# Optimization experiments

Measured on AMD Instinct MI355X. Metric: run time of the kernel, lower is better.

The kernel has to match this reference:

```python
import math
import jax, jax.numpy as jnp
from jax import lax

D_MODEL = 1024
BATCH = 2
SEQ = 16384
DEPTH = 2
DEC_BATCH = 16
DEC_SEQ = 2048

HEAD_DIM = 64
N_EVEN = (DEPTH + 1) // 2
N_ODD = DEPTH // 2
DA_HEADS = 4
DA_VDIM = 2 * HEAD_DIM
DA_QK = DA_HEADS * 2 * HEAD_DIM
DA_V = DA_HEADS * DA_VDIM
HY_CH = D_MODEL // 2
HY_ORDER = 2
HY_BANDS = 8
HY_EMB = 1 + 2 * HY_BANDS
HY_HIDDEN = 64
HY_FAST_DECAY = 0.3
HY_SLOW_DECAY = 1.5
HY_TARGET = 1e-2
EVEN_IN = 2 * DA_QK + DA_V + 3 * HY_CH
EVEN_OUT = DA_V + HY_CH
NA_HEADS = 8
GRID_W = 64
NA_ROWS_MAX = 8
NA_COLS = 16
NA_W = NA_HEADS * HEAD_DIM
WG_HEADS = 8
WG_KV_HEADS = 2
WG_WINDOW = 128
WG_BLOCK = 128
WG_Q = WG_HEADS * HEAD_DIM
WG_KV = WG_KV_HEADS * HEAD_DIM
ODD_IN = 3 * NA_W + WG_Q + 2 * WG_KV
ODD_OUT = NA_W + WG_Q
T5_BUCKETS = 32
T5_MAX_DIST = 128
T5_HEADS = 8
N_MEM = 256
MEM_HEADS = 4
MEM_W = MEM_HEADS * HEAD_DIM
D_FF = 4 * D_MODEL
Q_BLOCK = 128
EPS = 1e-6
NEG_INF = -1e30


def rms_f32(x, g):
    xf = x.astype(jnp.float32)
    return xf * lax.rsqrt(jnp.mean(xf * xf, axis=-1, keepdims=True) + EPS) * g.astype(jnp.float32)


def rmsnorm(x, g):
    return rms_f32(x, g).astype(x.dtype)


def t5_bucket(rel):
    half = T5_BUCKETS // 2
    exact = half // 2
    n = jnp.abs(rel)
    nf = jnp.maximum(n, 1).astype(jnp.float32)
    large = exact + (jnp.log(nf / exact) / math.log(T5_MAX_DIST / exact) * (half - exact)).astype(jnp.int32)
    large = jnp.minimum(large, half - 1)
    return jnp.where(rel > 0, half, 0) + jnp.where(n < exact, n, large)


def lambda_init(layer):
    return 0.8 - 0.6 * math.exp(-0.3 * layer)


def diff_attention(q, k, v, lam, q_gain, k_gain, sub_gain, t5_table, lam_init):
    B, L = q.shape[:2]
    nb = L // Q_BLOCK
    q = rms_f32(q, q_gain) * (HEAD_DIM ** -0.5)
    k = rms_f32(k, k_gain)
    v = v.astype(jnp.float32)
    lf = lam.astype(jnp.float32)
    lam_val = jnp.exp(jnp.sum(lf[0] * lf[1])) - jnp.exp(jnp.sum(lf[2] * lf[3])) + lam_init
    qb = jnp.moveaxis(q.reshape(B, nb, Q_BLOCK, DA_HEADS, 2, HEAD_DIM), 1, 0)
    kpos = jnp.arange(L, dtype=jnp.int32)
    table = t5_table.astype(jnp.float32)

    def block(args):
        i, qi = args
        qpos = i * Q_BLOCK + jnp.arange(Q_BLOCK, dtype=jnp.int32)
        bias = table[t5_bucket(kpos[None, :] - qpos[:, None])]
        bias = jnp.transpose(bias, (2, 0, 1)).reshape(DA_HEADS, 2, Q_BLOCK, L)
        s = jnp.einsum('bqhmd,bkhmd->bhmqk', qi, k) + bias[None]
        p = jax.nn.softmax(s, axis=-1)
        a = p[:, :, 0] - lam_val * p[:, :, 1]
        return jnp.einsum('bhqk,bkhd->bqhd', a, v)

    o = lax.map(block, (jnp.arange(nb, dtype=jnp.int32), qb))
    o = jnp.moveaxis(o, 0, 1).reshape(B, L, DA_HEADS, DA_VDIM)
    o = rms_f32(o, sub_gain) * (1.0 - lam_init)
    return o.reshape(B, L, DA_V)


def hyena_filters(L, w1, b1, freq, w2, b2, w3):
    t_idx = jnp.arange(L, dtype=jnp.float32)
    t01 = t_idx / max(L - 1, 1)
    w = 2.0 * math.pi * t_idx / L
    f = jnp.linspace(1e-4, HY_BANDS - 1, HY_BANDS, dtype=jnp.float32)
    ang = w[:, None] * f[None, :]
    z = jnp.concatenate([t01[:, None], jnp.cos(ang), -jnp.sin(ang)], axis=-1)
    fr = freq.astype(jnp.float32)
    h = jnp.sin(fr[0] * (z @ w1.astype(jnp.float32) + b1.astype(jnp.float32)))
    h = jnp.sin(fr[1] * (h @ w2.astype(jnp.float32) + b2.astype(jnp.float32)))
    h = (h @ w3.astype(jnp.float32)).reshape(L, HY_ORDER, 2, HY_CH)
    min_decay = math.log(HY_TARGET) / HY_SLOW_DECAY
    max_decay = math.log(HY_TARGET) / HY_FAST_DECAY
    deltas = jnp.abs(jnp.linspace(min_decay, max_decay, HY_CH, dtype=jnp.float32))
    h = h * jnp.exp(-t01[:, None] * deltas[None, :])[:, None, None, :]
    fwd, bwd = h[:, :, 0], h[:, :, 1]
    k2 = jnp.concatenate([fwd, jnp.zeros((1, HY_ORDER, HY_CH), jnp.float32), bwd[1:][::-1]], axis=0)
    k2 = k2 / jnp.sum(jnp.abs(k2), axis=0, keepdims=True)
    return jnp.fft.rfft(k2, n=2 * L, axis=0)


def hyena_mixer(u, conv_w, conv_b, skip, kf):
    L = u.shape[1]
    up = jnp.pad(u, ((0, 0), (1, 1), (0, 0)))
    uc = up[:, :-2] * conv_w[0] + up[:, 1:-1] * conv_w[1] + up[:, 2:] * conv_w[2] + conv_b
    v, x1, x2 = jnp.split(uc.astype(jnp.float32), 3, axis=-1)
    sk = skip.astype(jnp.float32)
    z = v
    for o, gate in enumerate((x1, x2)):
        zc = jnp.fft.irfft(jnp.fft.rfft(z, n=2 * L, axis=1) * kf[:, o][None], n=2 * L, axis=1)[:, :L]
        z = gate * (zc + sk[o] * z)
    return z


def neighbourhood_attention(q, k, v, q_gain, k_gain, rpb):
    B, L = q.shape[:2]
    rows = L // GRID_W
    kr = min(NA_ROWS_MAX, rows)
    q = rms_f32(q, q_gain) * (HEAD_DIM ** -0.5)
    k = rms_f32(k, k_gain).reshape(B, rows, GRID_W, NA_HEADS, HEAD_DIM)
    v = v.astype(jnp.float32).reshape(B, rows, GRID_W, NA_HEADS, HEAD_DIM)
    qr = jnp.moveaxis(q.reshape(B, rows, GRID_W, NA_HEADS, HEAD_DIM), 1, 0)
    cols = jnp.arange(GRID_W, dtype=jnp.int32)
    c_start = jnp.clip(cols - NA_COLS // 2, 0, GRID_W - NA_COLS)
    idx_c = c_start[:, None] + jnp.arange(NA_COLS, dtype=jnp.int32)[None, :]
    dc = idx_c - cols[:, None] + (NA_COLS - 1)
    rpb_f = rpb.astype(jnp.float32)

    def row(args):
        r, qi = args
        r_start = jnp.clip(r - kr // 2, 0, rows - kr)
        kg = lax.dynamic_slice_in_dim(k, r_start, kr, axis=1)[:, :, idx_c]
        vg = lax.dynamic_slice_in_dim(v, r_start, kr, axis=1)[:, :, idx_c]
        dr = r_start + jnp.arange(kr, dtype=jnp.int32) - r + (NA_ROWS_MAX - 1)
        bias = rpb_f[:, dr[None, :, None], dc[:, None, :]]
        s = jnp.einsum('bchd,bicjhd->bhcij', qi, kg) + bias[None]
        p = jax.nn.softmax(s.reshape(B, NA_HEADS, GRID_W, kr * NA_COLS), axis=-1).reshape(s.shape)
        return jnp.einsum('bhcij,bicjhd->bchd', p, vg)

    o = lax.map(row, (jnp.arange(rows, dtype=jnp.int32), qr))
    return jnp.moveaxis(o, 0, 1).reshape(B, L, NA_W)


def window_gqa(q, k, v, q_gain, k_gain, sink, t5_table):
    B, L = q.shape[:2]
    nb = L // WG_BLOCK
    grp = WG_HEADS // WG_KV_HEADS
    q = (rms_f32(q, q_gain) * (HEAD_DIM ** -0.5)).reshape(B, nb, WG_BLOCK, WG_KV_HEADS, grp, HEAD_DIM)
    k = rms_f32(k, k_gain)
    v = v.astype(jnp.float32)

    def band(t):
        tp = jnp.pad(t, ((0, 0), (WG_BLOCK, WG_BLOCK), (0, 0), (0, 0)))
        tp = tp.reshape(B, nb + 2, WG_BLOCK, WG_KV_HEADS, HEAD_DIM)
        return jnp.concatenate([tp[:, :-2], tp[:, 1:-1], tp[:, 2:]], axis=2)

    kb, vb = band(k), band(v)
    qi = jnp.arange(WG_BLOCK, dtype=jnp.int32)
    ki = jnp.arange(3 * WG_BLOCK, dtype=jnp.int32)
    rel = ki[None, :] - WG_BLOCK - qi[:, None]
    bias = t5_table.astype(jnp.float32)[t5_bucket(rel)]
    bias = jnp.transpose(bias, (2, 0, 1)).reshape(WG_KV_HEADS, grp, WG_BLOCK, 3 * WG_BLOCK)
    kpos = jnp.arange(nb, dtype=jnp.int32)[:, None] * WG_BLOCK - WG_BLOCK + ki[None, :]
    valid = (jnp.abs(rel) <= WG_WINDOW)[None] & ((kpos >= 0) & (kpos < L))[:, None, :]
    s = jnp.einsum('bnqgrd,bnkgd->bngrqk', q, kb) + bias[None, None]
    s = jnp.where(valid[None, :, None, None], s, NEG_INF)
    sink_l = jnp.broadcast_to(sink.astype(jnp.float32).reshape(WG_KV_HEADS, grp, 1, 1), s.shape[:-1] + (1,))
    p = jax.nn.softmax(jnp.concatenate([s, sink_l], axis=-1), axis=-1)[..., :-1]
    o = jnp.einsum('bngrqk,bnkgd->bnqgrd', p, vb)
    return o.reshape(B, L, WG_Q)


def memory_attention(x, mem, norm_g, mem_norm_g, wq, wkv, wo, qg, kg):
    B, L, _ = x.shape
    M = mem.shape[1]
    h = rmsnorm(x, norm_g)
    m = rmsnorm(mem, mem_norm_g)
    q = rms_f32((h @ wq).reshape(B, L, MEM_HEADS, HEAD_DIM), qg) * (HEAD_DIM ** -0.5)
    kv = (m @ wkv).reshape(B, M, 2, MEM_HEADS, HEAD_DIM)
    k = rms_f32(kv[:, :, 0], kg)
    v = kv[:, :, 1].astype(jnp.float32)
    p = jax.nn.softmax(jnp.einsum('blhd,bmhd->bhlm', q, k), axis=-1)
    o = jnp.einsum('bhlm,bmhd->blhd', p, v).reshape(B, L, MEM_W)
    return o.astype(x.dtype) @ wo


def sq_relu_mlp(x, g, w1, w2):
    h = rmsnorm(x, g) @ w1
    return jnp.square(jax.nn.relu(h)) @ w2


def trunk(x, mem, t5_table, norm_mix, norm_mem, norm_memkv, norm_mlp,
          w_in_even, da_q_gain, da_k_gain, da_lambda, da_sub_gain,
          hy_conv_w, hy_conv_b, hy_w1, hy_b1, hy_freq, hy_w2, hy_b2, hy_w3, hy_skip, w_out_even,
          w_in_odd, na_q_gain, na_k_gain, na_rpb, wg_q_gain, wg_k_gain, wg_sink, w_out_odd,
          mem_wq, mem_wkv, mem_wo, mem_q_gain, mem_k_gain, mlp_w1, mlp_w2):
    B, L, _ = x.shape
    for layer in range(DEPTH):
        h = rmsnorm(x, norm_mix[layer])
        if layer % 2 == 0:
            j = layer // 2
            proj = h @ w_in_even[j]
            qa, ka, va, ub = jnp.split(proj, [DA_QK, 2 * DA_QK, 2 * DA_QK + DA_V], axis=-1)
            oa = diff_attention(qa.reshape(B, L, DA_HEADS, 2, HEAD_DIM),
                                ka.reshape(B, L, DA_HEADS, 2, HEAD_DIM),
                                va.reshape(B, L, DA_HEADS, DA_VDIM),
                                da_lambda[j], da_q_gain[j], da_k_gain[j], da_sub_gain[j],
                                t5_table, lambda_init(layer))
            kf = hyena_filters(L, hy_w1[j], hy_b1[j], hy_freq[j], hy_w2[j], hy_b2[j], hy_w3[j])
            ob = hyena_mixer(ub, hy_conv_w[j], hy_conv_b[j], hy_skip[j], kf)
            mix = jnp.concatenate([oa, ob], axis=-1).astype(x.dtype) @ w_out_even[j]
        else:
            j = layer // 2
            proj = h @ w_in_odd[j]
            qc, kc, vc, qd, kd, vd = jnp.split(
                proj, [NA_W, 2 * NA_W, 3 * NA_W, 3 * NA_W + WG_Q, 3 * NA_W + WG_Q + WG_KV], axis=-1)
            oc = neighbourhood_attention(qc.reshape(B, L, NA_HEADS, HEAD_DIM),
# ... rest of the reference not shown
```

## Files before the change

kernel.hip:

```cpp
#include <hip/hip_runtime.h>
#include <hip/hip_cooperative_groups.h>
#include <cstdio>
namespace cg = cooperative_groups;

#define DI __device__ __forceinline__
#define PROBE 0
typedef unsigned short bf16_t;
using bf16x8 = __attribute__((ext_vector_type(8))) short;
using s16x4 = __attribute__((ext_vector_type(4))) short;
using f32x4 = __attribute__((ext_vector_type(4))) float;
#define MFMA16(a, b, c) __builtin_amdgcn_mfma_f32_16x16x32_bf16((a), (b), (c), 0, 0, 0)

constexpr int NTHR = 512;
constexpr int T_ALL = 65536;
constexpr int T_P = 32768;
constexpr int LP = 16384, LS = 2048;
constexpr int DM = 1024;
constexpr float EPS = 1e-6f;
constexpr float LOG2E = 1.4426950408889634f;
constexpr float QSCALE = 0.125f * 1.4426950408889634f;
constexpr int SMEM_BYTES = 144 * 1024;
constexpr size_t MiB = (size_t)1 << 20;

constexpr size_t WS_XB = 0;
// ... 356 lines not shown
          const int row = m0 + 128 * ai + 64 * wr + 16 * m + fr;
          float ss = 0.f;
#pragma unroll
          for (int bj = 0; bj < 2; ++bj) {
            const f32x4 a = acc[ai][bj][m][0] + xv[mm][bj][0], b = acc[ai][bj][m][1] + xv[mm][bj][1];
            float* op = sg.xout + (size_t)row * DM + sg.col + 32 * bj + 8 * fq;
            *(f32x4*)op = a; *(f32x4*)(op + 4) = b;
            if (sg.xb) { uint4 u; u.x = pack2(a[0], a[1]); u.y = pack2(a[2], a[3]); u.z = pack2(b[0], b[1]); u.w = pack2(b[2], b[3]); *(uint4*)(sg.xb + (size_t)row * DM + sg.col + 32 * bj + 8 * fq) = u; }
#pragma unroll
            for (int j = 0; j < 4; ++j) ss += a[j] * a[j] + b[j] * b[j];
          }
          if (sg.rs_out) {
            ss += __shfl_xor(ss, 16); ss += __shfl_xor(ss, 32);
            if (fq == 0) atomicAdd(sg.rs_out + row, ss);
          }
          __builtin_amdgcn_sched_barrier(0);
        }
        __builtin_amdgcn_sched_barrier(0);
      }
  }
}

template <bool NAT, class Sched, class SegFn>
DI void gemm_stream(const GemmArgs& ga, const Sched& S, const SegFn& segfn) {
  extern __shared__ __attribute__((aligned(16))) char shm[];
  LAS3 unsigned char* lds = (LAS3 unsigned char*)shm;
  const int tid = opaque((int)threadIdx.x), wid = __builtin_amdgcn_readfirstlane(tid >> 6), lane = tid & 63, wr = wid >> 2, wc = wid & 3, fr = lane & 15, fq = lane >> 4;
  const int nt = ga.K >> 6, kst = ga.ksplit >> 6;
  unsigned voffA[2], voffB[2];
#pragma unroll
  for (int i = 0; i < 2; ++i) {
    int R, C; g_stage_rc(tid * 16 + i * 8192, R, C);
    const int Rb = ((R & ~31) << 1) + s8_perm32(R & 31);
    voffA[i] = (unsigned)(R * ga.lda + C) * 2u; voffB[i] = (unsigned)(Rb * ga.ldw + C) * 2u;
  }
  const size_t hstepA = (size_t)128 * ga.lda * 2, hstepB = (size_t)32 * ga.ldw * 2;
  const unsigned ldsw = (unsigned)wid * 1024u;
  const int aoff = g_lds_byte(wr * 64 + fr, fq * 8), boff = g_lds_byte(wc * 32 + fr, fq * 8);
#define S8_SA(b, h) (((b) * 2 + (h)) * S8_HTB)
#define S8_SB(b, h) ((4 + (b) * 2 + (h)) * S8_HTB)
#define S8_STAGE(bufoff, gbase, voff) do { _Pragma("unroll") for (int _i = 0; _i < 2; ++_i) \
    __builtin_amdgcn_global_load_lds((const unsigned*)((const char*)(gbase) + (voff)[_i]), (LAS3 unsigned*)(lds + (bufoff) + ldsw + _i * 8192), 16, 0, 0); } while (0)
#define S8_LDA(dst, b, h) do { _Pragma("unroll") for (int m = 0; m < 4; ++m) _Pragma("unroll") for (int k = 0; k < 2; ++k) dst[m][k] = *(const LAS3 bf16x8*)(lds + S8_SA(b, h) + aoff + m * 2048 + k * 1024); } while (0)
#define S8_LDB(dst, b, h) do { _Pragma("unroll") for (int n = 0; n < 2; ++n) _Pragma("unroll") for (int k = 0; k < 2; ++k) dst[n][k] = *(const LAS3 bf16x8*)(lds + S8_SB(b, h) + boff + n * 2048 + k * 1024); } while (0)
#define S8_MMA(ai, bj, At, Bt) s8_mma<NAT>(acc[ai][bj], At, Bt)
#define S8_WAIT_V(n) asm volatile("s_waitcnt vmcnt(" #n ")" ::: "memory")
#define S8_WAIT_L(n) asm volatile("s_waitcnt lgkmcnt(" #n ")" ::: "memory")
#define S8_BAR __builtin_amdgcn_s_barrier()
#define S8_SCHED __builtin_amdgcn_sched_barrier(0)
  auto aptr = [&](const SUnit& u, int t) -> const char* {
    return (const char*)((t < kst ? ga.A0 + (size_t)t * 64 : ga.A1 + (size_t)(t - kst) * 64) + (size_t)u.m0 * ga.lda);
  };
  auto bptr = [&](const SUnit& u, int t) -> const char* { return (const char*)(ga.Wt + (size_t)u.n0 * ga.ldw + (size_t)t * 64); };
  SUnit cur, nxt; int ui = 0;
  if (!S.next(0, cur)) return;
  f32x4 acc[2][2][4][2];
#pragma unroll
  for (int a = 0; a < 2; ++a)
#pragma unroll
    for (int b = 0; b < 2; ++b)
#pragma unroll
      for (int m = 0; m < 4; ++m)
#pragma unroll
        for (int n = 0; n < 2; ++n) acc[a][b][m][n] = (f32x4){0.f, 0.f, 0.f, 0.f};
  bf16x8 At[4][2], B0[2][2], B1[2][2];
  Seg seg = segfn(cur, wc);
  { const char* cA = aptr(cur, 0); const char* cB = bptr(cur, 0); const char* cA1 = aptr(cur, 1); const char* cB1 = bptr(cur, 1);
    S8_STAGE(S8_SB(0, 0), cB, voffB); S8_STAGE(S8_SA(0, 0), cA, voffA); S8_STAGE(S8_SB(0, 1), cB + hstepB, voffB); S8_STAGE(S8_SA(0, 1), cA + hstepA, voffA);
    if (wr == 1) S8_BAR;
    S8_WAIT_V(4); S8_BAR;
    S8_STAGE(S8_SB(1, 0), cB1, voffB); S8_STAGE(S8_SA(1, 0), cA1, voffA); S8_STAGE(S8_SB(1, 1), cB1 + hstepB, voffB);
    S8_WAIT_V(6); S8_BAR; }
  for (;;) {
    const bool has_next = S.next(ui + 1, nxt);
    const SUnit nu = has_next ? nxt : cur;
#pragma unroll 1
    for (int t = 0; t < nt; t += 2) {
      const bool last = (t == nt - 2);
      const char* a1 = aptr(cur, t + 1);
      const char* a2 = last ? aptr(nu, 0) : aptr(cur, t + 2); const char* b2 = last ? bptr(nu, 0) : bptr(cur, t + 2);
      const char* a3 = last ? aptr(nu, 1) : aptr(cur, t + 3); const char* b3 = last ? bptr(nu, 1) : bptr(cur, t + 3);
      S8_LDB(B0, 0, 0); S8_SCHED; S8_LDA(At, 0, 0); S8_STAGE(S8_SA(1, 1), a1 + hstepA, voffA);
      S8_WAIT_L(8); S8_BAR; S8_WAIT_L(0); S8_MMA(0, 0, At, B0); S8_BAR; S8_SCHED;
      S8_LDB(B1, 0, 1); S8_STAGE(S8_SB(0, 0), b2, voffB);
      S8_BAR; S8_WAIT_L(0); S8_MMA(0, 1, At, B1); S8_BAR;
      S8_LDA(At, 0, 1); S8_STAGE(S8_SA(0, 0), a2, voffA);
      S8_BAR; S8_WAIT_L(0); S8_MMA(1, 0, At, B0); S8_BAR; S8_SCHED;
      S8_STAGE(S8_SB(0, 1), b2 + hstepB, voffB);
      S8_WAIT_V(6); S8_BAR; S8_MMA(1, 1, At, B1); S8_BAR;
      S8_LDB(B0, 1, 0); S8_SCHED; S8_LDA(At, 1, 0); S8_STAGE(S8_SA(0, 1), a2 + hstepA, voffA);
      S8_WAIT_L(8); S8_BAR; S8_WAIT_L(0); S8_MMA(0, 0, At, B0); S8_BAR; S8_SCHED;
      S8_LDB(B1, 1, 1); S8_STAGE(S8_SB(1, 0), b3, voffB);
      S8_BAR; S8_WAIT_L(0); S8_MMA(0, 1, At, B1); S8_BAR;
      S8_LDA(At, 1, 1); S8_STAGE(S8_SA(1, 0), a3, voffA);
      S8_BAR; S8_WAIT_L(0); S8_MMA(1, 0, At, B0); S8_BAR; S8_SCHED;
      S8_STAGE(S8_SB(1, 1), b3 + hstepB, voffB);
      S8_WAIT_V(6); S8_BAR; S8_MMA(1, 1, At, B1); S8_BAR;
    }
#ifndef S8_NOEPI
    { const int lane2 = opaque((int)__builtin_amdgcn_mbcnt_hi(~0u, __builtin_amdgcn_mbcnt_lo(~0u, 0u))); s8_epilogue<NAT>(acc, seg, cur.m0, wr, lane2 & 15, lane2 >> 4); }
#else
    if (seg.type == 77) *(f32x4*)(seg.xout + fr) = acc[0][0][0][0] + acc[1][1][3][1] + acc[0][1][2][0] + acc[1][0][1][1];
#endif
    if (!has_next) break;
#pragma unroll
    for (int a = 0; a < 2; ++a)
#pragma unroll
      for (int b = 0; b < 2; ++b)
#pragma unroll
        for (int m = 0; m < 4; ++m)
#pragma unroll
          for (int n = 0; n < 2; ++n) acc[a][b][m][n] = (f32x4){0.f, 0.f, 0.f, 0.f};
    cur = nxt; ++ui;
    seg = segfn(cur, wc);
  }
  S8_WAIT_V(0);
  if (wr == 0) S8_BAR;
  S8_BAR;
}

enum { AM_MEM = 0, AM_DIFF = 1, AM_WG = 2, AM_NA = 3 };
constexpr int ATT_LUT_OFS = 73728;
constexpr int ATT_O0_OFS = 77824;

template <int VD, int MODE>
DI void attn_core(char* smem, const bf16_t* Q, int ldq, const bf16_t* K, int ldk, const bf16_t* Vt, int ldv,
                  int qpos0, int kbeg, int kend, int nrows, float sink_l2, float (&O)[2][VD / 16][4]) {
  constexpr int NDB = VD / 16;
  constexpr int STAGE = 8192 + VD * 128;
  constexpr int NL = 1 + VD / 64;
  extern __shared__ __attribute__((aligned(16))) char shm[];
  const int tid = opaque((int)threadIdx.x), lane = tid & 63, wave = tid >> 6;
  const int l16 = lane & 15, g = lane >> 4;
  const float* lut = (const float*)(smem + ATT_LUT_OFS);
  bf16x8 qf[2][2];
#pragma unroll
  for (int qb = 0; qb < 2; ++qb)
#pragma unroll
    for (int kk = 0; kk < 2; ++kk) qf[qb][kk] = *(const bf16x8*)(Q + (size_t)(32 * wave + 16 * qb + l16) * ldq + 32 * kk + 8 * g);
  float m[2] = {-1e30f, -1e30f};
  f32x4 Oa[2][NDB], Ol[2];
#pragma unroll
  for (int qb = 0; qb < 2; ++qb) {
    Ol[qb] = (f32x4){0.f, 0.f, 0.f, 0.f};
#pragma unroll
    for (int db = 0; db < NDB; ++db) Oa[qb][db] = (f32x4){0.f, 0.f, 0.f, 0.f};
  }
  bf16x8 ones;
#pragma unroll
  for (int j = 0; j < 8; ++j) ones[j] = (short)0x3F80;
  const int wq0 = qpos0 + 32 * wave;
  const int srow = 8 * wave + (lane >> 3);
  const int schunk = (lane & 7) ^ (lane >> 3);
#define ATT_ISSUE(k0_, st_) do { \
    __builtin_amdgcn_global_load_lds((const unsigned*)(K + (size_t)((k0_) + srow) * ldk + 8 * schunk), (__attribute__((address_space(3))) unsigned*)(shm + (st_) * STAGE + wave * 1024), 16, 0, 0); \
    __builtin_amdgcn_global_load_lds((const unsigned*)(Vt + (size_t)(srow) * ldv + (k0_) + 8 * schunk), (__attribute__((address_space(3))) unsigned*)(shm + (st_) * STAGE + 8192 + wave * 1024), 16, 0, 0); \
    if (VD == 128) __builtin_amdgcn_global_load_lds((const unsigned*)(Vt + (size_t)(srow + 64) * ldv + (k0_) + 8 * schunk), (__attribute__((address_space(3))) unsigned*)(shm + (st_) * STAGE + 8192 + 8192 + wave * 1024), 16, 0, 0); } while (0)
  const int ntile = (kend - kbeg) >> 6;
  ATT_ISSUE(kbeg, 0);
  if (ntile > 1) { ATT_ISSUE(kbeg + 64, 1); asm volatile("s_waitcnt vmcnt(%0)" :: "n"(NL) : "memory"); }
  else asm volatile("s_waitcnt vmcnt(0)" ::: "memory");
  __builtin_amdgcn_s_barrier();
  int it = 0, st = 0;
  for (int k0 = kbeg; k0 < kend; k0 += 64, ++it) {
    { const int st2 = (st >= 1) ? st - 1 : 2; if (it + 2 < ntile) ATT_ISSUE(k0 + 128, st2); }
    const char* Ks = shm + st * STAGE; const char* Vs = Ks + 8192;
    bool active = true;
    if (MODE == AM_WG) active = !(k0 + 63 < wq0 - 128 || k0 > wq0 + 31 + 128);
    int na_rs = 0; const int qr = wq0 >> 6, kr = k0 >> 6;
    if (MODE == AM_NA) { na_rs = min(max(qr - 4, 0), nrows - 8); active = (kr >= na_rs && kr < na_rs + 8); }
    if (active) {
      float coff = 0.f;
      bool lut_tile = false;
      if (MODE == AM_DIFF) {
        if (k0 + 63 - wq0 <= -128) coff = lut[0];
        else if (k0 - (wq0 + 31) >= 128) coff = lut[256];
        else lut_tile = true;
      }
      float nsh[2];
#pragma unroll
      for (int qb = 0; qb < 2; ++qb) nsh[qb] = (m[qb] > -1e29f) ? (coff - m[qb]) : 0.f;
      f32x4 S[2][4];
#pragma unroll
      for (int kb = 0; kb < 4; ++kb) {
        bf16x8 kf0 = *(const bf16x8*)(Ks + (16 * kb + l16) * 128 + ((g ^ (l16 & 7)) << 4));
        bf16x8 kf1 = *(const bf16x8*)(Ks + (16 * kb + l16) * 128 + (((4 + g) ^ (l16 & 7)) << 4));
#pragma unroll
        for (int qb = 0; qb < 2; ++qb) {
          f32x4 z = (f32x4){nsh[qb], nsh[qb], nsh[qb], nsh[qb]};
          z = MFMA16(kf0, qf[qb][0], z);
          S[qb][kb] = MFMA16(kf1, qf[qb][1], z);
        }
      }
#pragma unroll
      for (int qb = 0; qb < 2; ++qb) {
        const int q = wq0 + 16 * qb + l16;
        if ((MODE == AM_DIFF && lut_tile) || MODE == AM_WG) {
#pragma unroll
          for (int kb = 0; kb < 4; ++kb)
#pragma unroll
            for (int r = 0; r < 4; ++r) {
              const int rel = k0 + 16 * kb + 4 * g + r - q;
              const int rc = min(max(rel, -128), 128);
              float sv = S[qb][kb][r] + lut[rc + 128];
              if (MODE == AM_WG && (rel > 128 || rel < -128)) sv = -1e30f;
              S[qb][kb][r] = sv;
            }
        } else if (MODE == AM_NA) {
          const int qc = q & 63;
          const int cs = min(max(qc - 8, 0), 48);
          const int dr = kr - qr + 7;
#pragma unroll
          for (int kb = 0; kb < 4; ++kb)
#pragma unroll
            for (int r = 0; r < 4; ++r) {
              const int kc = 16 * kb + 4 * g + r;
              const bool ok = (kc >= cs) && (kc < cs + 16);
              const int dc = min(max(kc - qc + 15, 0), 30);
              float sv = S[qb][kb][r] + lut[dr * 31 + dc];
              S[qb][kb][r] = ok ? sv : -1e30f;
            }
        }
      }
      float mx[2];
      bool need = false;
#pragma unroll
      for (int qb = 0; qb < 2; ++qb) {
        float v = -1e30f;
#pragma unroll
        for (int kb = 0; kb < 4; ++kb) v = fmaxf(v, fmaxf(fmaxf(S[qb][kb][0], S[qb][kb][1]), fmaxf(S[qb][kb][2], S[qb][kb][3])));
        v = fmaxf(v, __shfl_xor(v, 16)); v = fmaxf(v, __shfl_xor(v, 32));
        mx[qb] = v;
        need = need || (m[qb] <= -1e29f) || (v > 8.0f);
      }
      if (__any(need)) {
#pragma unroll
        for (int qb = 0; qb < 2; ++qb) {
          const bool lf = (m[qb] <= -1e29f);
          const float delta = lf ? mx[qb] : fmaxf(mx[qb], 0.f);
          const float alpha = lf ? 0.f : ex2(-delta);
          m[qb] = lf ? (mx[qb] + coff) : (m[qb] + delta);
          Ol[qb] *= alpha;
#pragma unroll
          for (int db = 0; db < NDB; ++db) Oa[qb][db] *= alpha;
#pragma unroll
          for (int kb = 0; kb < 4; ++kb)
#pragma unroll
            for (int r = 0; r < 4; ++r) S[qb][kb][r] -= delta;
        }
      }
#pragma unroll
      for (int qb = 0; qb < 2; ++qb)
#pragma unroll
        for (int kb = 0; kb < 4; ++kb)
#pragma unroll
          for (int r = 0; r < 4; ++r) S[qb][kb][r] = ex2(S[qb][kb][r]);
#pragma unroll
      for (int ks = 0; ks < 2; ++ks) {
        bf16x8 pf[2];
#pragma unroll
        for (int qb = 0; qb < 2; ++qb) {
          uint4 u;
          u.x = pack2(S[qb][2 * ks][0], S[qb][2 * ks][1]); u.y = pack2(S[qb][2 * ks][2], S[qb][2 * ks][3]);
          u.z = pack2(S[qb][2 * ks + 1][0], S[qb][2 * ks + 1][1]); u.w = pack2(S[qb][2 * ks + 1][2], S[qb][2 * ks + 1][3]);
          pf[qb] = __builtin_bit_cast(bf16x8, u);
          Ol[qb] = MFMA16(ones, pf[qb], Ol[qb]);
        }
#pragma unroll
        for (int db = 0; db < NDB; ++db) {
          const char* vrow = Vs + (16 * db + l16) * 128 + 8 * (g & 1);
          uint2 v0 = *(const uint2*)(vrow + (((4 * ks + (g >> 1)) ^ (l16 & 7)) << 4));
          uint2 v1 = *(const uint2*)(vrow + (((4 * ks + 2 + (g >> 1)) ^ (l16 & 7)) << 4));
          uint4 u; u.x = v0.x; u.y = v0.y; u.z = v1.x; u.w = v1.y;
          bf16x8 vf = __builtin_bit_cast(bf16x8, u);
#pragma unroll
          for (int qb = 0; qb < 2; ++qb) Oa[qb][db] = MFMA16(vf, pf[qb], Oa[qb][db]);
        }
      }
    }
    if (it + 2 < ntile) asm volatile("s_waitcnt vmcnt(%0)" :: "n"(NL) : "memory");
    else asm volatile("s_waitcnt vmcnt(0)" ::: "memory");
    asm volatile("s_waitcnt lgkmcnt(0)" ::: "memory");
    __builtin_amdgcn_s_barrier();
    st = (st == 2) ? 0 : st + 1;
  }
#pragma unroll
  for (int qb = 0; qb < 2; ++qb) {
    float lt = Ol[qb][0];
    if (MODE == AM_WG) lt += ex2(sink_l2 - m[qb]);
    const float inv = 1.0f / lt;
#pragma unroll
    for (int db = 0; db < NDB; ++db)
#pragma unroll
      for (int r = 0; r < 4; ++r) O[qb][db][r] = Oa[qb][db][r] * inv;
  }
}

template <int NDB>
DI void attn_store(bf16_t* dst, int ld, const float (&O)[2][NDB][4]) {
  const int lane = threadIdx.x & 63, wave = threadIdx.x >> 6, l16 = lane & 15, g = lane >> 4;
#pragma unroll
  for (int qb = 0; qb < 2; ++qb)
#pragma unroll
    for (int db = 0; db < NDB; ++db) {
      uint2 v; v.x = pack2(O[qb][db][0], O[qb][db][1]); v.y = pack2(O[qb][db][2], O[qb][db][3]);
      *(uint2*)(dst + (size_t)(32 * wave + 16 * qb + l16) * ld + 16 * db + 4 * g) = v;
    }
}

DI void seq_of_row(int row0, int& L, int& seq_row0, int& b_glob) {
  if (row0 < T_P) { L = LP; int b = row0 >> 14; seq_row0 = b << 14; b_glob = b; }
  else { L = LS; int b = (row0 - T_P) >> 11; seq_row0 = T_P + (b << 11); b_glob = 2 + b; }
}

DI void diff_item(char* smem, const Params& p, int item, bool dry = false) {
  bf16_t* QA = (bf16_t*)(p.ws + WS_R0);
  const bf16_t* KA = (const bf16_t*)((const char*)p.out + 192 * MiB);
  const bf16_t* VAt = (const bf16_t*)(p.ws + WS_R2);
  const float* misc_lut = (const float*)(p.ws + WS_MISC + MS_LUT);
  const float lam = *(const float*)(p.ws + WS_MISC + MS_LAM);
  int h, row0;
  if (item < 512) { h = item & 3; row0 = (item >> 2) * 256; }
  else { int i2 = item - 512; h = i2 & 3; row0 = T_P + (i2 >> 2) * 256; }
  int L, srow0, bg; seq_of_row(row0, L, srow0, bg);
  const int qpos0 = row0 - srow0;
  const bf16_t* Vt = VAt + chm_index(512, srow0, h * 128);
  float O[2][8][4];
  unsigned* o0s = (unsigned*)(smem + ATT_O0_OFS) + threadIdx.x;
  const int tid = threadIdx.x;
#pragma unroll 1
  for (int mp = 0; mp < 2; ++mp) {
    __syncthreads();
    for (int i = tid; i < 257; i += NTHR) ((float*)(smem + ATT_LUT_OFS))[i] = misc_lut[(h * 2 + mp) * 257 + i];
    __syncthreads();
    attn_core<128, AM_DIFF>(smem, QA + (size_t)row0 * 512 + h * 128 + mp * 64, 512, KA + (size_t)srow0 * 512 + h * 128 + mp * 64, 512,
                            Vt, L, qpos0, 0, L, 0, 0.f, O);
    if (mp == 0) {
#pragma unroll
      for (int qb = 0; qb < 2; ++qb)
#pragma unroll
        for (int db = 0; db < 8; ++db) { o0s[((qb * 8 + db) * 2) * NTHR] = pack2(O[qb][db][0], O[qb][db][1]); o0s[((qb * 8 + db) * 2 + 1) * NTHR] = pack2(O[qb][db][2], O[qb][db][3]); }
    }
  }
  const int tid2 = opaque((int)threadIdx.x);
  const int lane = tid2 & 63, l16 = lane & 15, g = lane >> 4;
  const float* sg = p.in[13];
#pragma unroll
  for (int qb = 0; qb < 2; ++qb) {
    float ss = 0.f;
#pragma unroll
    for (int db = 0; db < 8; ++db) {
      const unsigned w0 = o0s[((qb * 8 + db) * 2) * NTHR], w1 = o0s[((qb * 8 + db) * 2 + 1) * NTHR];
      float a0 = bf2f((unsigned short)(w0 & 0xffff)), a1 = bf2f((unsigned short)(w0 >> 16));
      float a2 = bf2f((unsigned short)(w1 & 0xffff)), a3 = bf2f((unsigned short)(w1 >> 16));
      O[qb][db][0] = a0 - lam * O[qb][db][0]; O[qb][db][1] = a1 - lam * O[qb][db][1];
      O[qb][db][2] = a2 - lam * O[qb][db][2]; O[qb][db][3] = a3 - lam * O[qb][db][3];
#pragma unroll
      for (int r = 0; r < 4; ++r) ss += O[qb][db][r] * O[qb][db][r];
    }
    ss += __shfl_xor(ss, 16); ss += __shfl_xor(ss, 32);
    const float sc = rsqrtf(ss * (1.0f / 128.0f) + EPS) * 0.8f;
#pragma unroll
    for (int db = 0; db < 8; ++db)
#pragma unroll
      for (int r = 0; r < 4; ++r) O[qb][db][r] *= sc * sg[16 * db + 4 * g + r];
  }
  if (dry) attn_store<8>((bf16_t*)(p.ws + 484 * MiB), 512, O); else attn_store<8>(QA + (size_t)row0 * 512 + h * 128, 512, O);
}

DI void wg_item(char* smem, const Params& p, int item, bool dry = false) {
  bf16_t* QD = (bf16_t*)(p.ws + WS_R3);
  const bf16_t* KD = (const bf16_t*)(p.ws + WS_KD);
  const bf16_t* VDt = (const bf16_t*)(p.ws + WS_VDT);
  const float* misc_lut = (const float*)(p.ws + WS_MISC + MS_LUT);
  const int hq = item & 7; const int row0 = (item >> 3) * 256;
  int L, srow0, bg; seq_of_row(row0, L, srow0, bg);
  const int qpos0 = row0 - srow0;
  const int kvh = hq >> 2;
  __syncthreads();
  for (int i = threadIdx.x; i < 257; i += NTHR) ((float*)(smem + ATT_LUT_OFS))[i] = misc_lut[hq * 257 + i];
  __syncthreads();
  float O[2][4][4];
  const int kbeg = max(0, qpos0 - 128), kend = min(L, qpos0 + 256 + 128);
  attn_core<64, AM_WG>(smem, QD + (size_t)row0 * 512 + hq * 64, 512, KD + (size_t)srow0 * 128 + kvh * 64, 128,
                       VDt + chm_index(128, srow0, kvh * 64), L, qpos0, kbeg, kend, 0, p.in[30][hq] * LOG2E, O);
  if (dry) attn_store<4>((bf16_t*)(p.ws + 484 * MiB), 512, O); else attn_store<4>(QD + (size_t)row0 * 512 + hq * 64, 512, O);
}

DI void na_item(char* smem, const Params& p, int item, bool dry = false) {
  bf16_t* QC = (bf16_t*)(p.ws + WS_R0);
  const bf16_t* KC = (const bf16_t*)(p.ws + WS_R1);
  const bf16_t* VCt = (const bf16_t*)(p.ws + WS_R2);
  const int h = item & 7; const int row0 = (item >> 3) * 256;
  int L, srow0, bg; seq_of_row(row0, L, srow0, bg);
  const int qpos0 = row0 - srow0;
  const int nrows = L >> 6;
  __syncthreads();
  for (int i = threadIdx.x; i < 465; i += NTHR) ((float*)(smem + ATT_LUT_OFS))[i] = p.in[27][h * 465 + i] * LOG2E;
  __syncthreads();
  const int qr0 = qpos0 >> 6;
  const int rs0 = min(max(qr0 - 4, 0), nrows - 8), rs3 = min(max(qr0 + 3 - 4, 0), nrows - 8);
  float O[2][4][4];
  attn_core<64, AM_NA>(smem, QC + (size_t)row0 * 512 + h * 64, 512, KC + (size_t)srow0 * 512 + h * 64, 512,
                       VCt + chm_index(512, srow0, h * 64), L, qpos0, rs0 * 64, (rs3 + 8) * 64, nrows, 0.f, O);
  if (dry) attn_store<4>((bf16_t*)(p.ws + 484 * MiB), 512, O); else attn_store<4>(QC + (size_t)row0 * 512 + h * 64, 512, O);
}

DI void mem_attn_tile(char* smem, const Params& p, int layer, int row0) {
  bf16_t* QM = (bf16_t*)(p.ws + WS_QM);
  const bf16_t* MK = (const bf16_t*)(p.ws + WS_MISC + MS_MK) + (size_t)layer * 18 * 256 * 256;
  const bf16_t* MVt = (const bf16_t*)(p.ws + WS_MISC + MS_MVT) + (size_t)layer * 18 * 256 * 256;
  int L, srow0, bg; seq_of_row(row0, L, srow0, bg);
#pragma unroll 1
  for (int h = 0; h < 4; ++h) {
    float O[2][4][4];
    attn_core<64, AM_MEM>(smem, QM + (size_t)row0 * 256 + h * 64, 256, MK + (size_t)bg * 256 * 256 + h * 64, 256,
                          MVt + ((size_t)(bg * 256 + h * 64) << 8), 256, 0, 0, 256, 0, 0.f, O);
    attn_store<4>(QM + (size_t)row0 * 256 + h * 64, 256, O);
  }
}

DI int PADI(int i) { return i + (i >> 5); }
DI float2 cmul(float2 a, float2 b) { return make_float2(a.x * b.x - a.y * b.y, a.x * b.y + a.y * b.x); }
DI float2 cmulc(float2 a, float2 b) { return make_float2(a.x * b.x + a.y * b.y, a.y * b.x - a.x * b.y); }
DI constexpr float C16(int m) { return m == 0 ? 1.f : m == 1 ? 0.92387953251128674f : m == 2 ? 0.70710678118654752f : m == 3 ? 0.38268343236508977f : m == 4 ? 0.f : m == 5 ? -0.38268343236508977f : m == 6 ? -0.70710678118654752f : -0.92387953251128674f; }
DI constexpr float S16(int m) { return m == 0 ? 0.f : m == 1 ? 0.38268343236508977f : m == 2 ? 0.70710678118654752f : m == 3 ? 0.92387953251128674f : m == 4 ? 1.f : m == 5 ? 0.92387953251128674f : m == 6 ? 0.70710678118654752f : 0.38268343236508977f; }

// ... 419 lines not shown
    else { s.type = SEG_CHM; s.dst = (bf16_t*)(p.ws + WS_VDT); s.CH = 128; s.col = col0 - 2176; }
  }
  return s;
}

struct SchedInproj { int xcd, jx, per, rows_per, nt_lo, nt_n;
  DI bool next(int i, SUnit& u) const { const int q = jx + i * per; if (q >= rows_per * nt_n) return false; u.m0 = (xcd * rows_per + q / nt_n) * 256; u.n0 = (nt_lo + q % nt_n) * 256; return true; } };
struct SchedOne { int m0, n0; bool valid;
  DI bool next(int i, SUnit& u) const { if (i > 0 || !valid) return false; u.m0 = m0; u.n0 = n0; return true; } };
struct SchedRow { int m0, n;
  DI bool next(int i, SUnit& u) const { if (i >= n) return false; u.m0 = m0; u.n0 = i * 256; return true; } };

DI void phase_inproj(char* smem, const Params& p, int layer) {
  const bf16_t* W = (const bf16_t*)(p.ws + WS_W);
  const int nxg = (gridDim.x >= 8 && (gridDim.x & 7) == 0) ? 8 : 1;
  {
    GemmArgs ga{(const bf16_t*)(p.ws + WS_XB), nullptr, 1 << 30, DM, W + (layer == 0 ? W_INE : W_INO), DM, DM};
    const int xc = blockIdx.x % nxg, jx = blockIdx.x / nxg, per = gridDim.x / nxg, rp = 256 / nxg;
    const float* rs = (const float*)(p.ws + WS_MISC + MS_RS) + (size_t)(layer * 3) * T_ALL;
    auto sf = [&](const SUnit& u, int wc) -> Seg { return seg_inproj(p, layer, u.n0 + 64 * wc, rs); };
    if (layer == 0) {
      gemm_stream<false>(ga, SchedInproj{xc, jx, per, rp, 0, 4}, sf);
      gemm_stream<true>(ga, SchedInproj{xc, jx, per, rp, 4, 8}, sf);
    } else {
      gemm_stream<false>(ga, SchedInproj{xc, jx, per, rp, 0, 4}, sf);
      gemm_stream<true>(ga, SchedInproj{xc, jx, per, rp, 4, 2}, sf);
      gemm_stream<false>(ga, SchedInproj{xc, jx, per, rp, 6, 3}, sf);
    }
  }
  if (layer == 0) {
    const int t2 = blockIdx.x; const int l = t2 / 36, r = t2 % 36;
    GemmArgs ga{(const bf16_t*)(p.ws + WS_R1), nullptr, 1 << 30, DM, W + W_KV + (size_t)(l & 1) * 512 * 1024, DM, DM};
    auto sfm = [&](const SUnit& u, int wc) -> Seg {
      Seg s{}; s.rs = (const float*)(p.ws + WS_MISC + MS_RSM); s.scale = 1.0f;
      const int col0 = u.n0 + 64 * wc;
      if (col0 < 256) { s.type = SEG_NORM; s.dst = (bf16_t*)(p.ws + WS_MISC + MS_MK) + (size_t)l * 18 * 256 * 256; s.ld = 256; s.col = col0; s.gain = p.in[36] + l * 64; }
      else { s.type = SEG_CHMEM; s.dst = (bf16_t*)(p.ws + WS_MISC + MS_MVT) + (size_t)l * 18 * 256 * 256; s.col = col0 - 256; }
      return s; };
    gemm_stream<false>(ga, SchedOne{(r >> 1) * 256, 0, t2 < 72 && (r & 1) == 0}, sfm);
    gemm_stream<true>(ga, SchedOne{(r >> 1) * 256, 256, t2 < 72 && (r & 1) == 1}, sfm);
  }
  (void)smem;
}

DI void phase_mixer0(char* smem, const Params& p) {
#pragma unroll 1
  for (int item = blockIdx.x; item < 2048; item += gridDim.x) {
    const int kind = item >> 9, idx = item & 511;
#ifndef SUBP
#define SUBP -1
#endif
    if (kind == 0 || kind == 2) {
      if (PROBE & 4) diff_item(smem, p, (kind == 2 ? 512 : 0) + idx, true);
      diff_item(smem, p, (kind == 2 ? 512 : 0) + idx);
    } else if (kind == 1) {
      if (PROBE & 8) hyena_item<14, 1, 1>(smem, p, idx, 0);
      hyena_item<14, 1, 1>(smem, p, idx, 0);
    } else {
      if (PROBE & 8) hyena_item<11, 4, 2>(smem, p, idx, T_P);
      hyena_item<11, 4, 2>(smem, p, idx, T_P);
    }
  }
}
DI void phase_mixer1(char* smem, const Params& p) {
#pragma unroll 1
  for (int item = blockIdx.x; item < 4096; item += gridDim.x) {
    if (PROBE & 16) { if (item < 2048) na_item(smem, p, item, true); else wg_item(smem, p, item - 2048, true); }
    if (item < 2048) na_item(smem, p, item); else wg_item(smem, p, item - 2048);
  }
}

DI void phase_post(char* smem, const Params& p, int layer, int part) {
  const bf16_t* W = (const bf16_t*)(p.ws + WS_W);
  float* RS = (float*)(p.ws + WS_MISC + MS_RS);
  bf16_t* XB = (bf16_t*)(p.ws + WS_XB);
  bf16_t* H0 = (bf16_t*)(p.ws + 195 * MiB);
  bf16_t* H1 = (bf16_t*)(p.ws + 323 * MiB);
  bf16_t* QM = (bf16_t*)(p.ws + WS_QM);
  const int wn = (threadIdx.x >> 6) & 1;
#pragma unroll 1
  for (int mt = blockIdx.x; mt < 256; mt += gridDim.x) {
    const int m0 = mt * 256;
    if (layer == 0 && part == 0) {
      const bf16_t* OBt = (const bf16_t*)(p.ws + WS_R3);
      bf16_t* OB = (bf16_t*)(p.ws + WS_R1);
      const int tid = threadIdx.x;
#pragma unroll 1
      for (int chunk = 0; chunk < 4; ++chunk) {
        __syncthreads();
        {
          const int c = tid >> 2, part = tid & 3;
          const uint4* src = (const uint4*)(OBt + chm_index(512, m0, chunk * 128 + c) + part * 64);
#pragma unroll
          for (int i = 0; i < 8; ++i) *(uint4*)(smem + c * 528 + part * 128 + i * 16) = src[i];
        }
        __syncthreads();
#pragma unroll 2
        for (int it = 0; it < 8; ++it) {
          const int item = it * NTHR + tid; const int t = item & 255, c8 = item >> 8;
          unsigned short v[8];
#pragma unroll
          for (int j = 0; j < 8; ++j) v[j] = *(const unsigned short*)(smem + (c8 * 8 + j) * 528 + t * 2);
          uint4 u; u.x = v[0] | ((unsigned)v[1] << 16); u.y = v[2] | ((unsigned)v[3] << 16); u.z = v[4] | ((unsigned)v[5] << 16); u.w = v[6] | ((unsigned)v[7] << 16);
          *(uint4*)(OB + (size_t)(m0 + t) * 512 + chunk * 128 + c8 * 8) = u;
        }
      }
      __syncthreads();
    }
#ifndef CHAINP
#define CHAINP -1
#endif
    if (part == 0) {
      GemmArgs ga{(const bf16_t*)(p.ws + WS_R0), (const bf16_t*)(p.ws + (layer == 0 ? WS_R1 : WS_R3)), 512, 512, W + (layer == 0 ? W_OUTE : W_OUTO), DM, DM};
      Seg s{}; s.type = SEG_RESID; s.xin0 = layer == 0 ? p.in[0] : nullptr; s.xin1 = layer == 0 ? p.in[1] : nullptr;
      s.xout = p.out; s.xb = XB; s.rs_out = RS + (size_t)(layer * 3 + 1) * T_ALL;
      gemm_stream<false>(ga, SchedRow{m0, 4}, [&](const SUnit& u, int wc) -> Seg { Seg t = s; t.col = u.n0 + 64 * wc; return t; });
    }
    if (part == 0) continue;
    if (CHAINP < 0 || CHAINP == 2) {
      GemmArgs ga{XB, nullptr, 1 << 30, DM, W + W_Q + (size_t)layer * 256 * 1024, DM, DM};
      Seg s{}; s.type = SEG_NORM; s.rs = RS + (size_t)(layer * 3 + 1) * T_ALL; s.dst = QM; s.ld = 256; s.gain = p.in[35] + layer * 64; s.scale = QSCALE;
      gemm_stream<false>(ga, SchedRow{m0, 1}, [&](const SUnit& u, int wc) -> Seg { Seg t = s; t.col = u.n0 + 64 * wc; return t; });
    }
    block_sync_global();
    if (CHAINP < 0 || CHAINP == 3) mem_attn_tile(smem, p, layer, m0);
    block_sync_global();
    if (CHAINP < 0 || CHAINP == 4) {
      GemmArgs ga{QM, nullptr, 1 << 30, 256, W + W_O + (size_t)layer * 1024 * 256, 256, 256};
      Seg s{}; s.type = SEG_RESID; s.xout = p.out; s.xb = XB; s.rs_out = RS + (size_t)(layer * 3 + 2) * T_ALL;
      gemm_stream<false>(ga, SchedRow{m0, 4}, [&](const SUnit& u, int wc) -> Seg { Seg t = s; t.col = u.n0 + 64 * wc; return t; });
    }
    block_sync_global();
    _Pragma("unroll 1") for (int hc = 0; hc < 2; ++hc) {
      {
        GemmArgs ga{XB, nullptr, 1 << 30, DM, W + W_1 + (size_t)layer * 4096 * 1024 + (size_t)hc * 2048 * 1024, DM, DM};
        Seg s{}; s.type = SEG_MLP1; s.rs = RS + (size_t)(layer * 3 + 2) * T_ALL; s.ld = 1024;
        gemm_stream<false>(ga, SchedRow{m0, 8}, [&](const SUnit& u, int wc) -> Seg { Seg t = s; t.dst = (u.n0 < 1024) ? H0 : H1; t.col = (u.n0 & 1023) + 64 * wc; return t; });
      }
      block_sync_global();
      {
        GemmArgs ga{H0, H1, 1024, 1024, W + W_2 + (size_t)layer * 4096 * 1024 + (size_t)hc * 2048, 4096, 2048};
        Seg s{}; s.type = SEG_RESID; s.xout = p.out;
        if (hc == 1 && layer == 0) { s.xb = XB; s.rs_out = RS + (size_t)3 * T_ALL; }
        gemm_stream<false>(ga, SchedRow{m0, 4}, [&](const SUnit& u, int wc) -> Seg { Seg t = s; t.col = u.n0 + 64 * wc; return t; });
      }
      block_sync_global();
    }
  }
  (void)wn;
}

__global__ void __launch_bounds__(NTHR) fwd_kernel(Params p, int ph_lo, int ph_hi) {
  extern __shared__ __attribute__((aligned(16))) char smem[];
#define RUN_PHASE(i_, call_) if (ph_lo <= (i_) && (i_) <= ph_hi) { if ((i_) > ph_lo) { __threadfence(); cg::this_grid().sync(); } call_; }
  RUN_PHASE(0, phase_prep(smem, p))
  if (PROBE & 1) { __syncthreads(); phase_prep(smem, p); }
  RUN_PHASE(1, phase_inproj(smem, p, 0))
  if (PROBE & 2) { __syncthreads(); phase_inproj(smem, p, 0); }
  RUN_PHASE(2, phase_mixer0(smem, p))
  RUN_PHASE(3, phase_post(smem, p, 0, 0))
  RUN_PHASE(4, phase_post(smem, p, 0, 1))
  RUN_PHASE(5, phase_inproj(smem, p, 1))
  if (PROBE & 2) { __syncthreads(); phase_inproj(smem, p, 1); }
  RUN_PHASE(6, phase_mixer1(smem, p))
  RUN_PHASE(7, phase_post(smem, p, 1, 0))
  RUN_PHASE(8, phase_post(smem, p, 1, 1))
}

#ifndef ONE_LAUNCH
#define ONE_LAUNCH 1
#endif

extern "C" void kernel_launch(void* const* d_in, const int* in_sizes, int n_in, void* d_out, int out_size, void* d_ws, size_t ws_size,
                              hipStream_t stream) {
  static int grid = 0;
  if (grid == 0) {
    if (n_in != 39 || ws_size < WS_NEED || out_size != T_ALL * DM) { fprintf(stderr, "kernel_launch: unexpected shapes n_in %d ws %zu out %d\n", n_in, ws_size, out_size); grid = -1; return; }
    if (hipFuncSetAttribute((const void*)fwd_kernel, hipFuncAttributeMaxDynamicSharedMemorySize, SMEM_BYTES) != hipSuccess) { fprintf(stderr, "hipFuncSetAttribute failed\n"); grid = -1; return; }
    int dev = 0, cus = 0, per_cu = 0;
    hipGetDevice(&dev);
    hipDeviceGetAttribute(&cus, hipDeviceAttributeMultiprocessorCount, dev);
    hipOccupancyMaxActiveBlocksPerMultiprocessor(&per_cu, (const void*)fwd_kernel, NTHR, SMEM_BYTES);
    if (per_cu < 1 || cus < 1) { fprintf(stderr, "occupancy query: %d blocks/CU, %d CUs\n", per_cu, cus); grid = -1; return; }
    grid = cus;
  }
  if (grid < 0) return;
  Params p{};
  for (int i = 0; i < 39; ++i) p.in[i] = (const float*)d_in[i];
  p.out = (float*)d_out; p.ws = (char*)d_ws;
#if ONE_LAUNCH
  int lo = 0, hi = 8;
  void* args[] = {&p, &lo, &hi};
  hipError_t e = hipLaunchCooperativeKernel((const void*)fwd_kernel, dim3(grid), dim3(NTHR), args, SMEM_BYTES, stream);
  if (e != hipSuccess) fprintf(stderr, "cooperative launch failed: %s\n", hipGetErrorString(e));
#else
  for (int ph = 0; ph <= 8; ++ph) hipLaunchKernelGGL(fwd_kernel, dim3(grid), dim3(NTHR), SMEM_BYTES, stream, p, ph, ph);
#endif
}
```

Before: 10.36 ms.

## Permute attention key rows so V fragments load as single 16-byte LDS reads

Reorders which key rows each MFMA lane holds in the QK^T product, with a matching new XOR swizzle on the K tile loads, so the P fragment lines up with contiguous V columns. The V operand can then be read with one 16-byte LDS load instead of two 8-byte loads plus repacking. The position math for the relative-bias and mask paths is updated to match. It also moves the row-max reduction so it only runs when a rescale is needed, and drops the extra threadfence before each grid sync. The risk is a swizzle or index mismatch, or LDS bank conflicts from the new K layout.

```diff
diff --git a/kernel.hip b/kernel.hip
--- a/kernel.hip
+++ b/kernel.hip
@@ -532,8 +532,9 @@
   const int wq0 = qpos0 + 32 * wave;
   const int srow = 8 * wave + (lane >> 3);
   const int schunk = (lane & 7) ^ (lane >> 3);
+  const int schunkK = (lane & 7) ^ ((wave & 3) | ((((lane >> 3) >> 1) & 1) << 2));
 #define ATT_ISSUE(k0_, st_) do { \
-    __builtin_amdgcn_global_load_lds((const unsigned*)(K + (size_t)((k0_) + srow) * ldk + 8 * schunk), (__attribute__((address_space(3))) unsigned*)(shm + (st_) * STAGE + wave * 1024), 16, 0, 0); \
+    __builtin_amdgcn_global_load_lds((const unsigned*)(K + (size_t)((k0_) + srow) * ldk + 8 * schunkK), (__attribute__((address_space(3))) unsigned*)(shm + (st_) * STAGE + wave * 1024), 16, 0, 0); \
     __builtin_amdgcn_global_load_lds((const unsigned*)(Vt + (size_t)(srow) * ldv + (k0_) + 8 * schunk), (__attribute__((address_space(3))) unsigned*)(shm + (st_) * STAGE + 8192 + wave * 1024), 16, 0, 0); \
     if (VD == 128) __builtin_amdgcn_global_load_lds((const unsigned*)(Vt + (size_t)(srow + 64) * ldv + (k0_) + 8 * schunk), (__attribute__((address_space(3))) unsigned*)(shm + (st_) * STAGE + 8192 + 8192 + wave * 1024), 16, 0, 0); } while (0)
   const int ntile = (kend - kbeg) >> 6;
@@ -563,8 +564,10 @@
       f32x4 S[2][4];
 #pragma unroll
       for (int kb = 0; kb < 4; ++kb) {
-        bf16x8 kf0 = *(const bf16x8*)(Ks + (16 * kb + l16) * 128 + ((g ^ (l16 & 7)) << 4));
-        bf16x8 kf1 = *(const bf16x8*)(Ks + (16 * kb + l16) * 128 + (((4 + g) ^ (l16 & 7)) << 4));
+        const int krow = 32 * (kb >> 1) + 8 * (l16 >> 2) + 4 * (kb & 1) + (l16 & 3);
+        const int kfz = ((krow >> 3) & 3) | (((krow >> 1) & 1) << 2);
+        bf16x8 kf0 = *(const bf16x8*)(Ks + krow * 128 + ((g ^ kfz) << 4));
+        bf16x8 kf1 = *(const bf16x8*)(Ks + krow * 128 + (((4 + g) ^ kfz) << 4));
 #pragma unroll
         for (int qb = 0; qb < 2; ++qb) {
           f32x4 z = (f32x4){nsh[qb], nsh[qb], nsh[qb], nsh[qb]};
@@ -580,7 +583,7 @@
           for (int kb = 0; kb < 4; ++kb)
 #pragma unroll
             for (int r = 0; r < 4; ++r) {
-              const int rel = k0 + 16 * kb + 4 * g + r - q;
+              const int rel = k0 + 32 * (kb >> 1) + 8 * g + 4 * (kb & 1) + r - q;
               const int rc = min(max(rel, -128), 128);
               float sv = S[qb][kb][r] + lut[rc + 128];
               if (MODE == AM_WG && (rel > 128 || rel < -128)) sv = -1e30f;
@@ -594,7 +597,7 @@
           for (int kb = 0; kb < 4; ++kb)
 #pragma unroll
             for (int r = 0; r < 4; ++r) {
-              const int kc = 16 * kb + 4 * g + r;
+              const int kc = 32 * (kb >> 1) + 8 * g + 4 * (kb & 1) + r;
               const bool ok = (kc >= cs) && (kc < cs + 16);
               const int dc = min(max(kc - qc + 15, 0), 30);
               float sv = S[qb][kb][r] + lut[dr * 31 + dc];
@@ -602,24 +605,24 @@
             }
         }
       }
-      float mx[2];
-      bool need = false;
-#pragma unroll
-      for (int qb = 0; qb < 2; ++qb) {
-        float v = -1e30f;
-#pragma unroll
-        for (int kb = 0; kb < 4; ++kb) v = fmaxf(v, fmaxf(fmaxf(S[qb][kb][0], S[qb][kb][1]), fmaxf(S[qb][kb][2], S[qb][kb][3])));
-        v = fmaxf(v, __shfl_xor(v, 16)); v = fmaxf(v, __shfl_xor(v, 32));
-        mx[qb] = v;
-        need = need || (m[qb] <= -1e29f) || (v > 8.0f);
-      }
+      bool need = (m[0] <= -1e29f) || (m[1] <= -1e29f);
+#pragma unroll
+      for (int qb = 0; qb < 2; ++qb)
+#pragma unroll
+        for (int kb = 0; kb < 4; ++kb)
+#pragma unroll
+          for (int r = 0; r < 4; ++r) need = need || (S[qb][kb][r] > 8.0f);
       if (__any(need)) {
 #pragma unroll
         for (int qb = 0; qb < 2; ++qb) {
+          float v = -1e30f;
+#pragma unroll
+          for (int kb = 0; kb < 4; ++kb) v = fmaxf(v, fmaxf(fmaxf(S[qb][kb][0], S[qb][kb][1]), fmaxf(S[qb][kb][2], S[qb][kb][3])));
+          v = fmaxf(v, __shfl_xor(v, 16)); v = fmaxf(v, __shfl_xor(v, 32));
           const bool lf = (m[qb] <= -1e29f);
-          const float delta = lf ? mx[qb] : fmaxf(mx[qb], 0.f);
+          const float delta = lf ? v : fmaxf(v, 0.f);
           const float alpha = lf ? 0.f : ex2(-delta);
-          m[qb] = lf ? (mx[qb] + coff) : (m[qb] + delta);
+          m[qb] = lf ? (v + coff) : (m[qb] + delta);
           Ol[qb] *= alpha;
 #pragma unroll
           for (int db = 0; db < NDB; ++db) Oa[qb][db] *= alpha;
@@ -648,11 +651,7 @@
         }
 #pragma unroll
         for (int db = 0; db < NDB; ++db) {
-          const char* vrow = Vs + (16 * db + l16) * 128 + 8 * (g & 1);
-          uint2 v0 = *(const uint2*)(vrow + (((4 * ks + (g >> 1)) ^ (l16 & 7)) << 4));
-          uint2 v1 = *(const uint2*)(vrow + (((4 * ks + 2 + (g >> 1)) ^ (l16 & 7)) << 4));
-          uint4 u; u.x = v0.x; u.y = v0.y; u.z = v1.x; u.w = v1.y;
-          bf16x8 vf = __builtin_bit_cast(bf16x8, u);
+          const bf16x8 vf = *(const bf16x8*)(Vs + (16 * db + l16) * 128 + (((4 * ks + g) ^ (l16 & 7)) << 4));
 #pragma unroll
           for (int qb = 0; qb < 2; ++qb) Oa[qb][db] = MFMA16(vf, pf[qb], Oa[qb][db]);
         }
@@ -1378,7 +1377,7 @@
 
 __global__ void __launch_bounds__(NTHR) fwd_kernel(Params p, int ph_lo, int ph_hi) {
   extern __shared__ __attribute__((aligned(16))) char smem[];
-#define RUN_PHASE(i_, call_) if (ph_lo <= (i_) && (i_) <= ph_hi) { if ((i_) > ph_lo) { __threadfence(); cg::this_grid().sync(); } call_; }
+#define RUN_PHASE(i_, call_) if (ph_lo <= (i_) && (i_) <= ph_hi) { if ((i_) > ph_lo) { cg::this_grid().sync(); } call_; }
   RUN_PHASE(0, phase_prep(smem, p))
   if (PROBE & 1) { __syncthreads(); phase_prep(smem, p); }
   RUN_PHASE(1, phase_inproj(smem, p, 0))
```

After: 9.916 ms. 4.3% less time.
